# Kernel optimization log

Measured on AMD Instinct MI355X. Metric: run time of the kernel, lower is better.

Reference implementation:

```python
import jax, jax.numpy as jnp
from jax import lax

D_MODEL = 1024
BATCH = 32
SEQ = 2048
DEPTH = 2

GRID_W = 64
CTX_LEN = 256
EPS = 1e-6
POOL_WINDOWS = (2, 4, 8, 16)
POOL_GROUPS = len(POOL_WINDOWS)
POOL_GROUP_DIM = D_MODEL // 8
POOL_WIDTH = POOL_GROUPS * POOL_GROUP_DIM
SGU_HEADS = 4
SGU_HEAD_DIM = D_MODEL // 8
SGU_WIDTH = SGU_HEADS * SGU_HEAD_DIM
CHUNK = 128
AB_IN = 2 * POOL_WIDTH + 3 * SGU_WIDTH
AB_MIX = POOL_WIDTH + SGU_WIDTH
FNET_HEADS = 4
FNET_HEAD_DIM = D_MODEL // 8
FNET_WIDTH = FNET_HEADS * FNET_HEAD_DIM
MLA_HEADS = 8
QK_NOPE = 64
QK_ROPE = 32
V_DIM = 64
Q_LORA = D_MODEL // 4
KV_LORA = D_MODEL // 8
MLA_WIDTH = MLA_HEADS * V_DIM
CD_IN = 2 * FNET_WIDTH + Q_LORA + KV_LORA + QK_ROPE + MLA_WIDTH
CD_MIX = FNET_WIDTH + MLA_WIDTH
ROPE_AXIS = QK_ROPE // 2
ROPE_BASE = 10000.0
Q_BLOCK = 128
ALPHA = (2 * DEPTH) ** 0.25
BETA = (8 * DEPTH) ** -0.25
N_EVEN = (DEPTH + 1) // 2
N_ODD = DEPTH // 2


def _layer_norm(x, g, b):
    xf = x.astype(jnp.float32)
    mu = jnp.mean(xf, axis=-1, keepdims=True)
    var = jnp.mean(jnp.square(xf - mu), axis=-1, keepdims=True)
    return ((xf - mu) * lax.rsqrt(var + EPS) * g + b).astype(x.dtype)


def _rms_norm(x, g):
    xf = x.astype(jnp.float32)
    y = xf * lax.rsqrt(jnp.mean(jnp.square(xf), axis=-1, keepdims=True) + EPS)
    return (y * g).astype(x.dtype)


def _adaln(cond, w_mod, b_mod):
    m = jax.nn.silu(cond) @ w_mod + b_mod
    return jnp.split(m, 3, axis=-1)


def _post_norm(x, y, gate, g, b):
    return _layer_norm(ALPHA * x + gate * y, g, b)


def _multiscale_pool(a, pool_w, pool_scale):
    bn, L, _ = a.shape
    cs = jnp.cumsum(a.astype(jnp.float32), axis=1)
    cs = jnp.pad(cs, ((0, 0), (1, 0), (0, 0)))
    t = jnp.arange(L)
    outs = []
    for g, w in enumerate(POOL_WINDOWS):
        lo = jnp.clip(t - w // 2, 0, L)
        hi = jnp.clip(t + w - w // 2, 0, L)
        seg = cs[:, :, g * POOL_GROUP_DIM:(g + 1) * POOL_GROUP_DIM]
        s = jnp.take(seg, hi, axis=1) - jnp.take(seg, lo, axis=1)
        outs.append(s / (hi - lo).astype(jnp.float32)[None, :, None])
    pooled = jnp.concatenate(outs, axis=-1).astype(a.dtype)
    d = (pooled - a).reshape(bn, L, POOL_GROUPS, POOL_GROUP_DIM)
    y = jnp.einsum('blgc,gcd->blgd', d, pool_w).reshape(bn, L, POOL_WIDTH)
    return y * pool_scale


def _chunk_sgu(u, v, w_s, b_s):
    bn, L, _ = v.shape
    nc = L // CHUNK
    vh = v.reshape(bn, L, SGU_HEADS, SGU_HEAD_DIM).astype(jnp.float32)
    mu = jnp.mean(vh, axis=-1, keepdims=True)
    var = jnp.mean(jnp.square(vh - mu), axis=-1, keepdims=True)
    vn = ((vh - mu) * lax.rsqrt(var + EPS)).astype(v.dtype)
    vn = vn.reshape(bn, nc, CHUNK, SGU_HEADS, SGU_HEAD_DIM)
    f = jnp.einsum('hij,bnjhc->bnihc', w_s, vn) + jnp.swapaxes(b_s, 0, 1)[:, :, None]
    return u * f.reshape(bn, L, SGU_WIDTH)


def _ab_mixer(h, w_in, pool_w, pool_scale, sgu_w, sgu_b, w_out):
    z = h @ w_in
    a, ga, u, v, gb = jnp.split(z, [POOL_WIDTH, 2 * POOL_WIDTH, 2 * POOL_WIDTH + SGU_WIDTH,
                                    2 * POOL_WIDTH + 2 * SGU_WIDTH], axis=-1)
    ya = _multiscale_pool(a, pool_w, pool_scale) * jax.nn.silu(ga)
    yb = _chunk_sgu(u, v, sgu_w, sgu_b) * jax.nn.silu(gb)
    return jnp.concatenate([ya, yb], axis=-1) @ w_out


def _fourier_mix(f, w_f):
    bn, L, _ = f.shape
    fh = f.reshape(bn, L, FNET_HEADS, FNET_HEAD_DIM).astype(jnp.float32)
    spec = jnp.fft.fft2(fh, axes=(1, 3), norm="ortho").real
    return spec.astype(f.dtype).reshape(bn, L, FNET_WIDTH) @ w_f


def _axial_tables(L, dtype):
    rows = L // GRID_W
    row = jnp.repeat(jnp.arange(rows), GRID_W).astype(jnp.float32)
    col = jnp.tile(jnp.arange(GRID_W), rows).astype(jnp.float32)
    inv = ROPE_BASE ** (-jnp.arange(0, ROPE_AXIS, 2, dtype=jnp.float32) / ROPE_AXIS)
    ang_r = (row[:, None] * inv)[:, None, :]
    ang_c = (col[:, None] * inv)[:, None, :]
    return (jnp.cos(ang_r).astype(dtype), jnp.sin(ang_r).astype(dtype),
            jnp.cos(ang_c).astype(dtype), jnp.sin(ang_c).astype(dtype))


def _rotate(x, cos, sin):
    half = x.shape[-1] // 2
    x1, x2 = x[..., :half], x[..., half:]
    return jnp.concatenate([x1 * cos - x2 * sin, x1 * sin + x2 * cos], axis=-1)


def _axial_rope(x, rope):
    cos_r, sin_r, cos_c, sin_c = rope
    return jnp.concatenate([_rotate(x[..., :ROPE_AXIS], cos_r, sin_r),
                            _rotate(x[..., ROPE_AXIS:], cos_c, sin_c)], axis=-1)


def _split_cd(z):
    o1 = FNET_WIDTH
    o2 = o1 + FNET_WIDTH
    o3 = o2 + Q_LORA
    o4 = o3 + KV_LORA
    o5 = o4 + QK_ROPE
    return jnp.split(z, [o1, o2, o3, o4, o5], axis=-1)


def _mla_q(cq, q_norm, w_q_up, rope):
    bn, L, _ = cq.shape
    q = (_rms_norm(cq, q_norm) @ w_q_up).reshape(bn, L, MLA_HEADS, QK_NOPE + QK_ROPE)
    if rope is not None:
        q = jnp.concatenate([q[..., :QK_NOPE], _axial_rope(q[..., QK_NOPE:], rope)], axis=-1)
    return q


def _mla_kv(ckv, kr, kv_norm, w_kv_up, rope):
    bn, L, _ = ckv.shape
    kv = (_rms_norm(ckv, kv_norm) @ w_kv_up).reshape(bn, L, MLA_HEADS, QK_NOPE + V_DIM)
    k_nope, v = kv[..., :QK_NOPE], kv[..., QK_NOPE:]
    kr = kr[:, :, None, :]
    if rope is not None:
        kr = _axial_rope(kr, rope)
    k = jnp.concatenate([k_nope, jnp.broadcast_to(kr, (bn, L, MLA_HEADS, QK_ROPE))], axis=-1)
    return k, v


def _block_attention(q, k, v):
    bn, L, H, dk = q.shape
    nb = L // Q_BLOCK
    scale = dk ** -0.5
    qb = q.reshape(bn, nb, Q_BLOCK, H, dk).transpose(1, 0, 2, 3, 4)

    def one(qi):
        s = jnp.einsum('bqhd,bkhd->bhqk', qi, k, preferred_element_type=jnp.float32) * scale
        p = jax.nn.softmax(s, axis=-1).astype(v.dtype)
        return jnp.einsum('bhqk,bkhd->bqhd', p, v)

    o = lax.map(one, qb)
    return o.transpose(1, 0, 2, 3, 4).reshape(bn, L, H * V_DIM)


def _cd_out(f_in, f_gate, attn, d_gate, fnet_w, w_out):
    yc = _fourier_mix(f_in, fnet_w) * jax.nn.silu(f_gate)
    yd = attn * jax.nn.silu(d_gate)
    return jnp.concatenate([yc, yd], axis=-1) @ w_out


def setup_inputs(seed: int = 0) -> dict:
    key = jax.random.key(seed)
    ks = jax.random.split(key, 32)

    def nrm(k, shape, scale):
        return jax.random.normal(k, shape, jnp.float32) * scale

    D = D_MODEL
    H = MLA_HEADS
    return {
        "x": nrm(ks[0], (BATCH, SEQ, D), 1.0),
        "c": nrm(ks[1], (BATCH, D), 1.0),
        "ctx": nrm(ks[2], (BATCH, CTX_LEN, D), 1.0),
        "c_ctx": nrm(ks[3], (D,), 1.0),
        "ab_w_mod": nrm(ks[4], (N_EVEN, D, 3 * D), 0.5 * D ** -0.5),
        "ab_b_mod": nrm(ks[5], (N_EVEN, 3 * D), 0.01),
        "ab_w_in": nrm(ks[6], (N_EVEN, D, AB_IN), D ** -0.5),
        "ab_pool_w": nrm(ks[7], (N_EVEN, POOL_GROUPS, POOL_GROUP_DIM, POOL_GROUP_DIM), POOL_GROUP_DIM ** -0.5),
        "ab_pool_scale": 1.0 + nrm(ks[8], (N_EVEN, POOL_WIDTH), 0.1),
        "ab_sgu_w": nrm(ks[9], (N_EVEN, SGU_HEADS, CHUNK, CHUNK), CHUNK ** -0.5),
        "ab_sgu_b": 1.0 + nrm(ks[10], (N_EVEN, SGU_HEADS, CHUNK), 0.01),
        "ab_w_out": nrm(ks[11], (N_EVEN, AB_MIX, D), BETA * AB_MIX ** -0.5),
        "ab_ln_g": 1.0 + nrm(ks[12], (N_EVEN, D), 0.1),
        "ab_ln_b": nrm(ks[13], (N_EVEN, D), 0.01),
        "cd_w_mod": nrm(ks[14], (N_ODD, D, 3 * D), 0.5 * D ** -0.5),
        "cd_b_mod": nrm(ks[15], (N_ODD, 3 * D), 0.01),
        "cd_w_in": nrm(ks[16], (N_ODD, D, CD_IN), D ** -0.5),
        "cd_fnet_w": nrm(ks[17], (N_ODD, FNET_WIDTH, FNET_WIDTH), FNET_WIDTH ** -0.5),
        "cd_q_norm": 1.0 + nrm(ks[18], (N_ODD, Q_LORA), 0.1),
        "cd_kv_norm": 1.0 + nrm(ks[19], (N_ODD, KV_LORA), 0.1),
        "cd_w_q_up": nrm(ks[20], (N_ODD, Q_LORA, H * (QK_NOPE + QK_ROPE)), Q_LORA ** -0.5),
        "cd_w_kv_up": nrm(ks[21], (N_ODD, KV_LORA, H * (QK_NOPE + V_DIM)), KV_LORA ** -0.5),
        "cd_w_out": nrm(ks[22], (N_ODD, CD_MIX, D), BETA * CD_MIX ** -0.5),
        "cd_ln_g": 1.0 + nrm(ks[23], (N_ODD, D), 0.1),
        "cd_ln_b": nrm(ks[24], (N_ODD, D), 0.01),
    }


def reference(x, c, ctx, c_ctx,
              ab_w_mod, ab_b_mod, ab_w_in, ab_pool_w, ab_pool_scale, ab_sgu_w, ab_sgu_b,
              ab_w_out, ab_ln_g, ab_ln_b,
              cd_w_mod, cd_b_mod, cd_w_in, cd_fnet_w, cd_q_norm, cd_kv_norm, cd_w_q_up,
              cd_w_kv_up, cd_w_out, cd_ln_g, cd_ln_b):
    L = x.shape[1]
    rope = _axial_tables(L, x.dtype)
    for i in range(DEPTH):
        last = i == DEPTH - 1
        j = i // 2
        if i % 2 == 0:
            sh, sc, gt = _adaln(c, ab_w_mod[j], ab_b_mod[j])
            h = x * (1.0 + sc[:, None]) + sh[:, None]
            y = _ab_mixer(h, ab_w_in[j], ab_pool_w[j], ab_pool_scale[j], ab_sgu_w[j], ab_sgu_b[j], ab_w_out[j])
            if not last:
                csh, csc, cgt = _adaln(c_ctx, ab_w_mod[j], ab_b_mod[j])
                hc = ctx * (1.0 + csc) + csh
                yc = _ab_mixer(hc, ab_w_in[j], ab_pool_w[j], ab_pool_scale[j], ab_sgu_w[j], ab_sgu_b[j], ab_w_out[j])
                ctx = _post_norm(ctx, yc, cgt, ab_ln_g[j], ab_ln_b[j])
            x = _post_norm(x, y, gt[:, None], ab_ln_g[j], ab_ln_b[j])
        else:
            csh, csc, cgt = _adaln(c_ctx, cd_w_mod[j], cd_b_mod[j])
            hc = ctx * (1.0 + csc) + csh
            fc_in, fc_gate, cq_c, ckv_c, kr_c, dc_gate = _split_cd(hc @ cd_w_in[j])
            k_ctx, v_ctx = _mla_kv(ckv_c, kr_c, cd_kv_norm[j], cd_w_kv_up[j], None)
            sh, sc, gt = _adaln(c, cd_w_mod[j], cd_b_mod[j])
            h = x * (1.0 + sc[:, None]) + sh[:, None]
            f_in, f_gate, cq, ckv, kr, d_gate = _split_cd(h @ cd_w_in[j])
            k_lat, v_lat = _mla_kv(ckv, kr, cd_kv_norm[j], cd_w_kv_up[j], rope)
            q = _mla_q(cq, cd_q_norm[j], cd_w_q_up[j], rope)
            attn = _block_attention(q, jnp.concatenate([k_ctx, k_lat], axis=1),
                                    jnp.concatenate([v_ctx, v_lat], axis=1))
            y = _cd_out(f_in, f_gate, attn, d_gate, cd_fnet_w[j], cd_w_out[j])
            if not last:
                qc = _mla_q(cq_c, cd_q_norm[j], cd_w_q_up[j], None)
                attn_c = _block_attention(qc, k_ctx, v_ctx)
                yc = _cd_out(fc_in, fc_gate, attn_c, dc_gate, cd_fnet_w[j], cd_w_out[j])
                ctx = _post_norm(ctx, yc, cgt, cd_ln_g[j], cd_ln_b[j])
            x = _post_norm(x, y, gt[:, None], cd_ln_g[j], cd_ln_b[j])
    return x
```

## Files before the change

### kernel.hip

```cpp
#include <hip/hip_runtime.h>
#include <hip/hip_cooperative_groups.h>
namespace cg = cooperative_groups;
#include <stdint.h>
#include <cstdio>

typedef unsigned short bf16_t;
typedef _Float16 h16_t;

#define DI __device__ __forceinline__
DI float bf2f(bf16_t v) { return __uint_as_float(((unsigned)v) << 16); }
DI bf16_t f2bf(float f) { unsigned u = __float_as_uint(f); u += 0x7fffu + ((u >> 16) & 1u); return (bf16_t)(u >> 16); }
DI float silu(float x) { return x / (1.f + expf(-x)); }
DI float wave_sum(float v) {
#pragma unroll
    for (int o = 1; o < 64; o <<= 1) v += __shfl_xor(v, o);
    return v;
}

constexpr int NB = 32, SEQ = 2048, DM = 1024, CTXL = 256;
constexpr int NLAT = NB * SEQ;
constexpr int NCTX = NB * CTXL;
constexpr int NROW = NLAT + NCTX;
constexpr int ABIN = 2560, CDIN = 1952, Z1LD = 2048;
#define Z0OFF(ss, row) ((((size_t)(ss)) * NROW + (size_t)(row)) * 128)
constexpr float EPS = 1e-6f;
constexpr float ALPHA = 1.41421356237309515f;
constexpr float QSCALE = 0.10206207261596577f * 1.4426950408889634f;

constexpr size_t MiB = 1u << 20;
constexpr size_t OFF_A = 0;
constexpr size_t OFF_KR = 448 * MiB;
constexpr size_t OFF_R0C = 432 * MiB;
constexpr size_t OFF_B = 144 * MiB;
constexpr size_t OFF_ZC1 = 400 * MiB;
constexpr size_t OFF_KV = 504 * MiB;
constexpr size_t OFF_T1 = 648 * MiB;
constexpr size_t OFF_MIX1 = 792 * MiB;
constexpr size_t OFF_FT = 792 * MiB;
constexpr size_t OFF_DFT = 920 * MiB;
constexpr size_t OFF_W = 936 * MiB;
constexpr size_t OFF_WIN0 = OFF_W, OFF_WOUT0 = OFF_W + 5 * MiB, OFF_WIN1 = OFF_W + 7 * MiB, OFF_WOUT1 = OFF_W + 11 * MiB, OFF_WFN = OFF_W + 13 * MiB, OFF_WQ = OFF_W + 14 * MiB, OFF_WKV = OFF_W + 15 * MiB, OFF_WPOOL = OFF_W + 15 * MiB + 512 * 1024, OFF_WSGU = OFF_WPOOL + 128 * 1024;
constexpr size_t OFF_SMALL = 952 * MiB;
constexpr size_t OFF_MOD0 = OFF_SMALL, OFF_MOD1 = OFF_SMALL + 512 * 1024, OFF_COS = OFF_SMALL + 1024 * 1024, OFF_SIN = OFF_COS + 8192,
                 OFF_RQ = OFF_SMALL + 2 * MiB, OFF_RKV = OFF_SMALL + 3 * MiB, OFF_ROPE = OFF_SMALL + 4608 * 1024, OFF_CTL = OFF_SMALL + 5 * MiB, OFF_ST1 = OFF_SMALL + 6 * MiB;
constexpr size_t CTL_BYTES = 64 * 1024;

struct RowInfo { int b, t, L, modrow, base; };
DI RowInfo rowinfo(int row) {
    RowInfo r;
    if (row < NLAT) { r.b = row >> 11; r.t = row & 2047; r.L = SEQ; r.modrow = r.b; r.base = r.b * SEQ; }
    else { int rc = row - NLAT; r.b = rc >> 8; r.t = rc & 255; r.L = CTXL; r.modrow = 32; r.base = NLAT + r.b * CTXL; }
    return r;
}


namespace pg8 {
#define PG8_LAS __attribute__((address_space(3)))
typedef unsigned short bf16_t;
typedef short bf16x8 __attribute__((ext_vector_type(8)));
typedef float f32x4 __attribute__((ext_vector_type(4)));
typedef unsigned u32x4 __attribute__((ext_vector_type(4)));
constexpr int BM = 256, BK = 64, HALF = 128, HTB = HALF * BK * 2  , STAGE_BYTES = 8 * HTB, NXCD = 8, WGM = 8;

__host__ __device__ __forceinline__ int lds_byte(int r, int c) { const int st = (r >> 4) * 2 + (c >> 5), rr = r & 15, cc = c & 31, ob = rr * 64 + cc * 2; return st * 1024 + (ob ^ (((ob >> 9) & 1) << 5)); }
__host__ __device__ __forceinline__ void stage_rc(int b, int& R, int& C) { const int st = b / 1024, sb = b % 1024, swz = sb ^ (((sb >> 9) & 1) << 5); R = (st >> 1) * 16 + swz / 64; C = (st & 1) * 32 + (swz % 64) / 2; }
__host__ __device__ __forceinline__ int perm32(int rho) { const int n = rho >> 4, i = rho & 15; return 8 * (i >> 2) + 4 * n + (i & 3); }

struct Unit { int pm, pn; };
struct Gemm { const bf16_t* A; const bf16_t* Bt; int M, N, K, lda, ldb, pad; };

struct StaticOrder {
    int nM, nN, nwg, G, c;
    __host__ __device__ void init(int M, int N, int G_, int c_) { nM = M / BM; nN = N / BM; nwg = nM * nN; G = G_; c = c_; }
    __host__ __device__ bool next(int i, Unit& u) const {
        const long L = (long)i * G + c; if (L >= nwg) return false;
        int wgid = (int)L; { const int q = nwg / NXCD, r = nwg % NXCD, xcd = wgid % NXCD, off = wgid / NXCD; wgid = (xcd < r ? xcd * (q + 1) : r * (q + 1) + (xcd - r) * q) + off; }
        const int nig = WGM * nN, gid = wgid / nig, fm = gid * WGM, gsz = (nM - fm) < WGM ? (nM - fm) : WGM;
// ... 137 lines not shown
        if constexpr (ALIGN_EPI) { if (wr == 0) PG8_BAR; }
        if constexpr (!Epi::AFTER_DRAIN) { E(acc, cur, wr, wc, fr, fq); S.done(cur); }
        if (!has_next) break;
#pragma unroll
        for (int a = 0; a < 2; ++a)
#pragma unroll
            for (int b = 0; b < 2; ++b)
#pragma unroll
                for (int m = 0; m < 4; ++m)
#pragma unroll
                    for (int n = 0; n < 2; ++n) acc[a][b][m][n] = (f32x4){0.f, 0.f, 0.f, 0.f};
        cur = nxt; cA = nA; cB = nB; ++ui;
        if constexpr (ALIGN_EPI) { if (wr == 1) PG8_BAR; }
    }
    PG8_WAIT_V(0);
    if constexpr (!ALIGN_EPI) { if (wr == 0) PG8_BAR; }
    PG8_BAR;
    if constexpr (Epi::AFTER_DRAIN) { E.fused(acc, cur, wr, wc, fr, fq, lds, wid, lane); S.done(cur); }
#undef PG8_SA
#undef PG8_SB
#undef PG8_STAGE
#undef PG8_LDA
#undef PG8_LDB
#undef PG8_MMA
#undef PG8_WAIT_V
#undef PG8_WAIT_L
#undef PG8_BAR
#undef PG8_SCHED
}
}

namespace pg8 {
typedef _Float16 h16x2 __attribute__((ext_vector_type(2)));
DI unsigned pk_h2(float a, float b) { h16x2 t = {(_Float16)a, (_Float16)b}; return __builtin_bit_cast(unsigned, t); }
DI float silu_fast(float x) { return x * __builtin_amdgcn_rcpf(1.f + __builtin_amdgcn_exp2f(-1.4426950408889634f * x)); }

DI void rope_cs4(float pos, int n, f32x4& cs, f32x4& sn) {
    constexpr float F[8] = {0.15915494309189535f, 0.050329212104487035f, 0.015915494309189534f, 0.0050329212104487035f, 0.0015915494309189534f, 0.00050329212104487035f, 0.00015915494309189535f, 0.000050329212104487035f};
#pragma unroll
    for (int i = 0; i < 4; ++i) { const float r = pos * F[4 * n + i]; cs[i] = __builtin_amdgcn_cosf(r); sn[i] = __builtin_amdgcn_sinf(r); }
}
struct EpiZ0 {
    static constexpr bool PERM = true, AFTER_DRAIN = false;
    bf16_t* Z0;
    DI void operator()(const f32x4 (&acc)[2][2][4][2], const Unit& u, int wr, int wc, int fr, int fq) const {
        asm volatile("" : "+v"(fr), "+v"(fq));
        const int row0 = u.pm * BM + wr * 64 + fr, cw = wc * 32 + 8 * fq;
        const bool ug = u.pn >= 4 && u.pn < 8, sg = u.pn == 2 || u.pn == 3;
        const int colb = u.pn < 4 ? u.pn * BM : ug ? 1024 + 128 * (u.pn - 4) : 1536 + BM * (u.pn - 8);
#pragma unroll
        for (int ai = 0; ai < 2; ++ai)
#pragma unroll
            for (int m = 0; m < 4; ++m) {
                bf16_t* orow = Z0 + Z0OFF(colb >> 7, row0 + ai * HALF + m * 16) + cw;
                if (ug) {
                    const f32x4 u0 = acc[ai][0][m][0], u1 = acc[ai][0][m][1], g0 = acc[ai][1][m][0], g1 = acc[ai][1][m][1];
                    u32x4 w; w.x = cvt_pk_bf16(u0[0] * silu_fast(g0[0]), u0[1] * silu_fast(g0[1])); w.y = cvt_pk_bf16(u0[2] * silu_fast(g0[2]), u0[3] * silu_fast(g0[3]));
                    w.z = cvt_pk_bf16(u1[0] * silu_fast(g1[0]), u1[1] * silu_fast(g1[1])); w.w = cvt_pk_bf16(u1[2] * silu_fast(g1[2]), u1[3] * silu_fast(g1[3]));
                    *(u32x4*)orow = w;
                } else {
#pragma unroll
                    for (int bj = 0; bj < 2; ++bj) { f32x4 v0 = acc[ai][bj][m][0], v1 = acc[ai][bj][m][1];
                        if (sg) {
#pragma unroll
                            for (int i = 0; i < 4; ++i) { v0[i] = silu_fast(v0[i]); v1[i] = silu_fast(v1[i]); } }
                        u32x4 w; w.x = cvt_pk_bf16(v0[0], v0[1]); w.y = cvt_pk_bf16(v0[2], v0[3]); w.z = cvt_pk_bf16(v1[0], v1[1]); w.w = cvt_pk_bf16(v1[2], v1[3]);
                        *(u32x4*)(orow + (size_t)bj * NROW * 128) = w; }
                }
            }
    }
};
struct EpiOut0 {
    static constexpr bool PERM = true, AFTER_DRAIN = false;
    const float* x; const float* ctx; const float* MOD0; h16_t* R0; h16_t* R0C;
    DI void operator()(const f32x4 (&acc)[2][2][4][2], const Unit& u, int wr, int wc, int fr, int fq) const {
        asm volatile("" : "+v"(fr), "+v"(fq));
        const int row0 = u.pm * BM + wr * 64 + fr, col0 = u.pn * BM + wc * 32 + 8 * fq;
        const bool lat = u.pm < 256;
        const float* gate = MOD0 + (lat ? (u.pm >> 3) : 32) * 3072 + 2048 + col0;
        const float* xb = (lat ? x + (size_t)row0 * DM : ctx + (size_t)(row0 - NLAT) * DM) + col0;
        h16_t* ob = (lat ? R0 + (size_t)row0 * 2048 : R0C + (size_t)(row0 - NLAT) * DM) + col0; const size_t os = lat ? 2048 : DM;
        f32x4 gv[2][2];
#pragma unroll
        for (int bj = 0; bj < 2; ++bj)
#pragma unroll
            for (int n = 0; n < 2; ++n) gv[bj][n] = *(const f32x4*)(gate + bj * HALF + 4 * n);
        f32x4 xa[2][2][2], xc[2][2][2];
#define EO0_LOAD(X, bt) do { _Pragma("unroll") for (int mm = 0; mm < 2; ++mm) _Pragma("unroll") for (int bj = 0; bj < 2; ++bj) _Pragma("unroll") for (int n = 0; n < 2; ++n) \
            X[mm][bj][n] = *(const f32x4*)(xb + (size_t)(((bt) >> 1) * HALF + (((bt) & 1) * 2 + mm) * 16) * DM + bj * HALF + 4 * n); } while (0)
#define EO0_STORE(X, bt) do { _Pragma("unroll") for (int mm = 0; mm < 2; ++mm) _Pragma("unroll") for (int bj = 0; bj < 2; ++bj) { const int ai_ = (bt) >> 1, m_ = ((bt) & 1) * 2 + mm; \
            const f32x4 v0 = X[mm][bj][0] * ALPHA + gv[bj][0] * acc[ai_][bj][m_][0], v1 = X[mm][bj][1] * ALPHA + gv[bj][1] * acc[ai_][bj][m_][1]; \
            u32x4 w; w.x = pk_h2(v0[0], v0[1]); w.y = pk_h2(v0[2], v0[3]); w.z = pk_h2(v1[0], v1[1]); w.w = pk_h2(v1[2], v1[3]); \
            *(u32x4*)(ob + (size_t)(ai_ * HALF + m_ * 16) * os + bj * HALF) = w; } } while (0)
        EO0_LOAD(xa, 0); EO0_LOAD(xc, 1);
        EO0_STORE(xa, 0); EO0_LOAD(xa, 2);
        EO0_STORE(xc, 1); EO0_LOAD(xc, 3);
        EO0_STORE(xa, 2); EO0_STORE(xc, 3);
#undef EO0_LOAD
#undef EO0_STORE
    }
};
struct EpiRowScale {
    static constexpr bool PERM = true, AFTER_DRAIN = false;
    bf16_t* O; const float* rs; int ldc; int pad;
    DI void operator()(const f32x4 (&acc)[2][2][4][2], const Unit& u, int wr, int wc, int fr, int fq) const {
        asm volatile("" : "+v"(fr), "+v"(fq));
        const int row0 = u.pm * BM + wr * 64 + fr, col0 = u.pn * BM + wc * 32 + 8 * fq;
        f32x4 pq[2][4];
#pragma unroll
        for (int ai = 0; ai < 2; ++ai)
#pragma unroll
            for (int m = 0; m < 4; ++m) pq[ai][m] = *(const f32x4*)(rs + (size_t)(row0 + ai * HALF + m * 16) * 4);
#pragma unroll
        for (int ai = 0; ai < 2; ++ai)
#pragma unroll
            for (int m = 0; m < 4; ++m) {
                const int row = row0 + ai * HALF + m * 16; const f32x4 p4 = pq[ai][m];
                const float sc = __builtin_amdgcn_rsqf(((p4[0] + p4[1]) + (p4[2] + p4[3])) * (1.f / 128.f) + EPS);
                bf16_t* orow = O + (size_t)row * ldc + col0;
#pragma unroll
// ... 426 lines not shown
#pragma unroll
        for (int r = 0; r < 16; ++r) { const float il = __builtin_amdgcn_rcpf(wsf[32 + crow(r, hi)]); const int q = crow(r, hi);
            *(LAS bf16_t*)(ost + q * 128 + r32 * 2) = f2bf(o0[r] * il); *(LAS bf16_t*)(ost + q * 128 + 64 + r32 * 2) = f2bf(o1[r] * il); }
        v4u gvv[4];
#pragma unroll
        for (int i = 0; i < 4; ++i) gvv[i] = *(const v4u*)(Z1 + (size_t)(row0 + i * 8 + (lane >> 3)) * Z1LD + 1440 + h * 64 + (lane & 7) * 8);
#pragma unroll
        for (int i = 0; i < 4; ++i) {
            const int row = i * 8 + (lane >> 3), ch = lane & 7;
            const v4u ov = *(const LAS v4u*)(ost + row * 128 + ch * 16);
            const v4u gv = gvv[i];
            v4u w;
#pragma unroll
            for (int j = 0; j < 4; ++j) { const float a0 = __uint_as_float(ov[j] << 16), a1 = __uint_as_float(ov[j] & 0xffff0000u), g0 = __uint_as_float(gv[j] << 16), g1 = __uint_as_float(gv[j] & 0xffff0000u);
                w[j] = cvtpk(a0 * pg8::silu_fast(g0), a1 * pg8::silu_fast(g1)); }
            *(v4u*)(MIX1 + (size_t)(row0 + row) * DM + 512 + h * 64 + ch * 8) = w;
        }
        if (MODE != 0) ATT_BAR_REAL();
    }
}
}

#define XB_TMO      128
#define XB_XCNT(j)  (256  + 64 * (j))
#define XB_XSUB(j)  (1280 + 64 * (j))
#define XB_XGEN(j)  (2304 + 64 * (j))
#define XB_TOP      3328
#define XB_TOPGEN   3392
#define XCD_BAR_WORDS 3456
#define XB_SPIN_CAP (1u << 18)

__device__ __forceinline__ unsigned xb_ld(unsigned* p)              { return __hip_atomic_load(p, __ATOMIC_RELAXED, __HIP_MEMORY_SCOPE_AGENT); }
__device__ __forceinline__ unsigned xb_add(unsigned* p, unsigned v) { return __hip_atomic_fetch_add(p, v, __ATOMIC_RELAXED, __HIP_MEMORY_SCOPE_AGENT); }
__device__ __forceinline__ unsigned xb_xcc_id() { return (unsigned)__builtin_amdgcn_s_getreg((3 << 11) | 20) & 0xFu; }
#define XB_SPIN(cond, bar) do { unsigned _sp = 0; while (cond) { __builtin_amdgcn_s_sleep(1); \
    if ((++_sp & 255u) == 0u) { if (xb_ld(&(bar)[XB_TMO])) break; if (_sp > XB_SPIN_CAP) { atomicAdd(&(bar)[XB_TMO], 1u); break; } } } } while (0)

namespace mixp {
typedef short bf16x8 __attribute__((ext_vector_type(8)));
typedef short s16x4 __attribute__((ext_vector_type(4)));
typedef float f32x16 __attribute__((ext_vector_type(16)));
constexpr int WSTR = 272, XSTR = 320, ASTR = 272;
constexpr int OFF_WT = 0, OFF_X = 128 * WSTR, OFF_AH = OFF_X + 128 * XSTR, LDS_TOTAL = OFF_AH + 144 * ASTR;
DI void unpack8(const v4u& v, float (&f)[8]) {
#pragma unroll
    for (int i = 0; i < 4; ++i) { f[2 * i] = __uint_as_float(v[i] << 16); f[2 * i + 1] = __uint_as_float(v[i] & 0xffff0000u); } }
DI v4u pack8(const float (&f)[8]) { return (v4u){att::cvtpk(f[0], f[1]), att::cvtpk(f[2], f[3]), att::cvtpk(f[4], f[5]), att::cvtpk(f[6], f[7])}; }

template <bool POOL>
DI void mixer_items(LAS unsigned char* L, const int gh, const bf16_t* Z0, const float* pscale, const float* sgu_b, bf16_t* MIX0, unsigned* flag, const unsigned need, unsigned* bar) {
    int tid_ = threadIdx.x; asm volatile("" : "+v"(tid_));
    const int tid = tid_, lane = tid & 63, r32 = lane & 31, hi = lane >> 5, wid = __builtin_amdgcn_readfirstlane(tid >> 6), wr = wid >> 1, wc = wid & 1;
    const int G = gridDim.x, c = blockIdx.x;
    const int l16 = lane & 15, q4 = l16 >> 2, p4 = l16 & 3, cgrp = (lane >> 4) & 1;
    constexpr int NPRE = POOL ? 5 : 4;
    v4u pre[NPRE], gA[4];
    const int cstep = G >> 3, nchunk = NROW / 128;
#define MIX_PREFETCH(chunk_) do { const int rb_ = (chunk_) * 128; \
        if (POOL) { const RowInfo ri_ = rowinfo(rb_); \
            _Pragma("unroll") for (int i = 0; i < 5; ++i) { const int e = tid + NT * i, rr = e >> 4, ch = e & 15, t = ri_.t - 8 + rr; \
                if (e < 144 * 16 && t >= 0 && t < ri_.L) pre[i] = *(const v4u*)(Z0 + Z0OFF(gh, ri_.base + t) + ch * 8); } \
        } else { const bf16_t* vp_ = Z0 + Z0OFF(12 + gh, rb_ + (tid >> 2)) + (tid & 3) * 32; \
            _Pragma("unroll") for (int k = 0; k < 4; ++k) pre[k] = *(const v4u*)(vp_ + k * 8); } } while (0)
    int chunk = c >> 3; bool waited = false;
    if (chunk < nchunk) MIX_PREFETCH(chunk);
    for (; chunk < nchunk; chunk += cstep) {
        const int row_base = chunk * 128;
        const RowInfo ri = rowinfo(row_base);
        __syncthreads();
        if (POOL) {
#pragma unroll
            for (int i = 0; i < 5; ++i) { const int e = tid + NT * i, rr = e >> 4, ch = e & 15, t = ri.t - 8 + rr;
                if (e < 144 * 16 && t >= 0 && t < ri.L) *(LAS v4u*)(L + OFF_AH + rr * ASTR + ch * 16) = pre[i]; }
        } else {
            const int tl = tid >> 2, cq = tid & 3;
            float f[4][8]; float sm = 0.f;
#pragma unroll
            for (int k = 0; k < 4; ++k) { unpack8(pre[k], f[k]);
#pragma unroll
                for (int i = 0; i < 8; ++i) sm += f[k][i]; }
            sm += __shfl_xor(sm, 1); sm += __shfl_xor(sm, 2);
            const float mu = sm * (1.f / 128.f); float qs = 0.f;
#pragma unroll
            for (int k = 0; k < 4; ++k)
#pragma unroll
                for (int i = 0; i < 8; ++i) { f[k][i] -= mu; qs += f[k][i] * f[k][i]; }
            qs += __shfl_xor(qs, 1); qs += __shfl_xor(qs, 2);
            const float rs = rsqrtf(qs * (1.f / 128.f) + EPS);
#pragma unroll
            for (int k = 0; k < 4; ++k) {
#pragma unroll
                for (int i = 0; i < 8; ++i) f[k][i] *= rs;
                *(LAS v4u*)(L + OFF_X + tl * XSTR + (cq * 4 + k) * 16) = pack8(f[k]); }
        }
#pragma unroll
        for (int it = 0; it < 4; ++it) { const size_t grow = (size_t)row_base + 32 * wr + it * 8 + (lane >> 3); const int col = 64 * wc + (lane & 7) * 8;
            gA[it] = *(const v4u*)(Z0 + Z0OFF((POOL ? 4 : 8) + gh, grow) + col); }
        if (flag && !waited && chunk + cstep >= NLAT / 128) {
            if (threadIdx.x == 0) { XB_SPIN(xb_ld(flag) < need, bar); __builtin_amdgcn_fence(__ATOMIC_ACQUIRE, "agent"); asm volatile("s_waitcnt vmcnt(0)" ::: "memory"); }
            __syncthreads(); waited = true; }
        if (chunk + cstep < nchunk) MIX_PREFETCH(chunk + cstep);
        __syncthreads();
        if (POOL) {
            const int w = 2 << gh, ch = tid & 15, ts = (tid >> 4) * 4, t0 = ri.t;
            float acc[8];
#pragma unroll
            for (int i = 0; i < 8; ++i) acc[i] = 0.f;
            int lo = t0 + ts - (w >> 1); if (lo < 0) lo = 0; int hh = t0 + ts + (w >> 1); if (hh > ri.L) hh = ri.L;
            for (int tt = lo; tt < hh; ++tt) { float f[8]; { const v4u tv = *(const LAS v4u*)(L + OFF_AH + (tt - t0 + 8) * ASTR + ch * 16); unpack8(tv, f); }
#pragma unroll
                for (int i = 0; i < 8; ++i) acc[i] += f[i]; }
#pragma unroll
            for (int k = 0; k < 4; ++k) {
                const int t = t0 + ts + k;
                if (k) { int nlo = t - (w >> 1); if (nlo < 0) nlo = 0; int nhh = t + (w >> 1); if (nhh > ri.L) nhh = ri.L;
                    if (nhh > hh) { float f[8]; { const v4u tv = *(const LAS v4u*)(L + OFF_AH + (hh - t0 + 8) * ASTR + ch * 16); unpack8(tv, f); }
#pragma unroll
                        for (int i = 0; i < 8; ++i) acc[i] += f[i]; }
                    if (nlo > lo) { float f[8]; { const v4u tv = *(const LAS v4u*)(L + OFF_AH + (lo - t0 + 8) * ASTR + ch * 16); unpack8(tv, f); }
#pragma unroll
                        for (int i = 0; i < 8; ++i) acc[i] -= f[i]; }
                    lo = nlo; hh = nhh; }
                const float inv = 1.f / (float)(hh - lo);
                float a[8], d[8]; { const v4u tv = *(const LAS v4u*)(L + OFF_AH + (ts + k + 8) * ASTR + ch * 16); unpack8(tv, a); }
#pragma unroll
                for (int i = 0; i < 8; ++i) d[i] = acc[i] * inv - a[i];
                *(LAS v4u*)(L + OFF_X + (ts + k) * WSTR + ch * 16) = pack8(d);
            }
            __syncthreads();
        }
        f32x16 acc0, acc1;
#pragma unroll
        for (int r = 0; r < 16; ++r) { acc0[r] = 0.f; acc1[r] = 0.f; }
        if (POOL) {
            const LAS unsigned char* ap = L + OFF_X + (32 * wr + r32) * WSTR + hi * 16;
            const LAS unsigned char* bp = L + OFF_WT + (64 * wc + r32) * WSTR + hi * 16;
#pragma unroll
            for (int ks = 0; ks < 8; ++ks) {
                const bf16x8 a = *(const LAS bf16x8*)(ap + ks * 32), b0 = *(const LAS bf16x8*)(bp + ks * 32), b1 = *(const LAS bf16x8*)(bp + 32 * WSTR + ks * 32);
                acc0 = __builtin_amdgcn_mfma_f32_32x32x16_bf16(a, b0, acc0, 0, 0, 0); acc1 = __builtin_amdgcn_mfma_f32_32x32x16_bf16(a, b1, acc1, 0, 0, 0); }
        } else {
            const LAS unsigned char* ap = L + OFF_WT + (32 * wr + r32) * WSTR + hi * 16;
            const LAS unsigned char* vb = L + OFF_X + (8 * hi + q4) * XSTR + (64 * wc + 16 * cgrp + 4 * p4) * 2;
#pragma unroll
            for (int ks = 0; ks < 8; ++ks) {
                const bf16x8 a = *(const LAS bf16x8*)(ap + ks * 32);
                const LAS unsigned char* vk = vb + ks * 16 * XSTR;
                const s16x4 l0 = att::vtr(vk), h0 = att::vtr(vk + 4 * XSTR), l1 = att::vtr(vk + 64), h1 = att::vtr(vk + 4 * XSTR + 64);
                const bf16x8 b0 = {l0[0], l0[1], l0[2], l0[3], h0[0], h0[1], h0[2], h0[3]}, b1 = {l1[0], l1[1], l1[2], l1[3], h1[0], h1[1], h1[2], h1[3]};
                acc0 = __builtin_amdgcn_mfma_f32_32x32x16_bf16(a, b0, acc0, 0, 0, 0); acc1 = __builtin_amdgcn_mfma_f32_32x32x16_bf16(a, b1, acc1, 0, 0, 0); }
        }
        __syncthreads();
        LAS unsigned char* ost = L + OFF_X + wid * 4096;
#pragma unroll
        for (int r = 0; r < 16; ++r) { const int q = att::crow(r, hi);
            *(LAS bf16_t*)(ost + q * 128 + r32 * 2) = f2bf(acc0[r]); *(LAS bf16_t*)(ost + q * 128 + 64 + r32 * 2) = f2bf(acc1[r]); }
        f32x4g ps0 = {0.f, 0.f, 0.f, 0.f}, ps1 = ps0; float biasv[4] = {0.f, 0.f, 0.f, 0.f};
        if (POOL) { ps0 = *(const f32x4g*)(pscale + gh * 128 + 64 * wc + (lane & 7) * 8); ps1 = *(const f32x4g*)(pscale + gh * 128 + 64 * wc + (lane & 7) * 8 + 4); }
        else {
#pragma unroll
            for (int it = 0; it < 4; ++it) biasv[it] = sgu_b[gh * 128 + 32 * wr + it * 8 + (lane >> 3)]; }
#pragma unroll
        for (int it = 0; it < 4; ++it) {
            const int row = it * 8 + (lane >> 3), ch = lane & 7, col = 64 * wc + ch * 8;
            const size_t grow = (size_t)row_base + 32 * wr + row;
            float y[8]; { const v4u tv = *(const LAS v4u*)(ost + row * 128 + ch * 16); unpack8(tv, y); }
            float o[8];
            if (POOL) {
                float ga[8]; unpack8(gA[it], ga);
#pragma unroll
                for (int i = 0; i < 8; ++i) o[i] = y[i] * (i < 4 ? ps0[i & 3] : ps1[i & 3]) * ga[i];
                *(v4u*)(MIX0 + grow * DM + gh * 128 + col) = pack8(o);
            } else {
                float ug[8]; unpack8(gA[it], ug);
                const float bias = biasv[it];
#pragma unroll
                for (int i = 0; i < 8; ++i) o[i] = (y[i] + bias) * ug[i];
                *(v4u*)(MIX0 + grow * DM + 512 + gh * 128 + col) = pack8(o);
            }
        }
    }
#undef MIX_PREFETCH
}
DI void mixer_phase(unsigned char* lds_generic, const bf16_t* Z0, const bf16_t* WPOOL, const bf16_t* WSGU, const float* pscale, const float* sgu_b, bf16_t* MIX0, unsigned* flag, const unsigned need, unsigned* bar) {
    LAS unsigned char* L = (LAS unsigned char*)lds_generic;
    const int tid = threadIdx.x, j = blockIdx.x & 7, gh = j & 3;
    {   const bf16_t* W = (j < 4 ? WPOOL : WSGU) + gh * 16384;
        __syncthreads();
#pragma unroll
        for (int i = 0; i < 4; ++i) { const int e = tid + NT * i, row = e >> 4, ch = e & 15; *(LAS v4u*)(L + OFF_WT + row * WSTR + ch * 16) = *(const v4u*)(W + row * 128 + ch * 8); }
    }
    if (j < 4) mixer_items<true>(L, gh, Z0, pscale, sgu_b, MIX0, flag, need, bar); else mixer_items<false>(L, gh, Z0, pscale, sgu_b, MIX0, flag, need, bar);
}
}
struct XcdBarrier {
    unsigned* bar; unsigned x;
    volatile LAS unsigned* st;
};

__device__ __forceinline__ XcdBarrier xcd_barrier_post(unsigned* bar, volatile LAS unsigned* st) {
    XcdBarrier b; b.bar = bar; b.x = xb_xcc_id(); b.st = st;
    if (threadIdx.x == 0) (void)xb_add(&bar[XB_XCNT(b.x)], 1u);
    return b;
}
__device__ __forceinline__ void xcd_barrier_complete(unsigned* bar, unsigned x, unsigned& nloc, unsigned& nx) {
    const unsigned G = gridDim.x * gridDim.y * gridDim.z;
    unsigned sum, cnt, mine, sp = 0u;
    for (;;) {
        sum = 0u; cnt = 0u; mine = 0u;
#pragma unroll
        for (unsigned j = 0; j < 16; ++j) { const unsigned c = xb_ld(&bar[XB_XCNT(j)]); sum += c; cnt += (c > 0u) ? 1u : 0u; mine = (j == x) ? c : mine; }
        if (sum == G) break;
        __builtin_amdgcn_s_sleep(1);
        if ((++sp & 255u) == 0u) { if (xb_ld(&bar[XB_TMO])) break; if (sp > XB_SPIN_CAP) { atomicAdd(&bar[XB_TMO], 1u); break; } }
    }
    nloc = mine > 0u ? mine : 1u; nx = cnt > 0u ? cnt : 1u;
}

__device__ __forceinline__ void xcd_barrier(const XcdBarrier& b) {
    asm volatile("s_waitcnt vmcnt(0)" ::: "memory");
    __syncthreads();
    if (threadIdx.x == 0) {
        unsigned* bar = b.bar;
        __builtin_amdgcn_s_waitcnt(0);
        unsigned nloc = b.st[0], nx = b.st[1];
        if (nloc == 0u) { xcd_barrier_complete(bar, b.x, nloc, nx); b.st[0] = nloc; b.st[1] = nx; }
        const unsigned old = xb_add(&bar[XB_XSUB(b.x)], 1u);
        const unsigned gen = old / nloc;
        if (old + 1u == (gen + 1u) * nloc) {
            __builtin_amdgcn_fence(__ATOMIC_RELEASE, "agent");
            asm volatile("s_waitcnt vmcnt(0)" ::: "memory");
            const unsigned og = xb_add(&bar[XB_TOP], 1u);
            const unsigned tg = og / nx;
            if (og + 1u == (tg + 1u) * nx) xb_add(&bar[XB_TOPGEN], 1u);
            else XB_SPIN(xb_ld(&bar[XB_TOPGEN]) == tg, bar);
            __builtin_amdgcn_fence(__ATOMIC_ACQUIRE, "agent");
            xb_add(&bar[XB_XGEN(b.x)], 1u);
            asm volatile("s_waitcnt vmcnt(0)" ::: "memory");
        } else {
// ... 208 lines not shown
            return;
        }
        if (part & 1) {
            for (int it = gw; it < I2; it += NGW) transpose_item(cd_w_in, DM, CDIN, nullptr, WIN1, DM, scr, it, lane);
            for (int i = pb * NT + threadIdx.x; i < 96 * 1024 / 8; i += PG * NT) ((v4u*)(WIN1 + (size_t)CDIN * DM))[i] = (v4u){0u, 0u, 0u, 0u};
            if (part == 1) { __syncthreads(); return; }
        }
        for (int it = gw; it < I3 + I5 + I6; it += NGW) {
            int r = it;
            if (r < I3) { transpose_item(cd_w_out, DM, DM, nullptr, WOUT1, DM, scr, r, lane); continue; } r -= I3;
            if (r < I5) { transpose_item(cd_w_q_up, 256, 768, cd_q_norm, WQ, 256, scr, r, lane); continue; } r -= I5;
            transpose_item(cd_w_kv_up, 128, 1024, cd_kv_norm, WKV, 256, scr, r, lane);
        }
        for (int i = pb * NT + threadIdx.x; i < 1024 * 16; i += PG * NT) ((v4u*)(WKV + (size_t)(i >> 4) * 256 + 128))[i & 15] = (v4u){0u, 0u, 0u, 0u};
        for (int i = pb * NT + threadIdx.x; i < 2048 * 128; i += PG * NT) {
            const int m = i >> 7, l0 = (i & 127) * 8, grp = m >> 9, k = 2 * (m & 511) + (grp & 1); const bool sn = grp >= 2; float v[8];
#pragma unroll
            for (int j = 0; j < 8; ++j) { const int l = l0 + j; const float a = (float)((k * l) & 2047) * (1.f / 1024.f);
                v[j] = !sn ? cospif(a) : (k == 0 ? ((l & 1) ? -1.f : 1.f) : sinpif(a)); }
            ((v4u*)DFT)[i] = (v4u){pk2(v[0], v[1]), pk2(v[2], v[3]), pk2(v[4], v[5]), pk2(v[6], v[7])};
        }
        {   LAS float* colb = scr;
            for (int it = gw; it < 4 * 512; it += NGW) {
                const int h = it >> 9, n = it & 511;
                LDS_WAIT(); asm volatile("" ::: "memory");
                colb[lane] = cd_fnet_w[(size_t)(h * 128 + lane) * 512 + n]; colb[64 + lane] = cd_fnet_w[(size_t)(h * 128 + 64 + lane) * 512 + n];
                LDS_WAIT(); asm volatile("" ::: "memory");
                float a0 = 0.f, a1 = 0.f, a2 = 0.f, a3 = 0.f;
#pragma unroll 8
                for (int cc = 0; cc < 128; ++cc) { const float wv = colb[cc]; const int p0 = (lane * cc) & 127, p1 = ((64 + lane) * cc) & 127;
                    a0 += ctab[p0] * wv; a1 += ctab[p1] * wv; a2 -= ctab[128 + p0] * wv; a3 -= ctab[128 + p1] * wv; }
                bf16_t* wrow = WFN + (size_t)n * 1024 + h * 128;
                wrow[lane] = f2bf(a0 * (1.f / 512.f)); wrow[64 + lane] = f2bf(a1 * (1.f / 512.f)); wrow[512 + lane] = f2bf(a2 * (1.f / 512.f)); wrow[512 + 64 + lane] = f2bf(a3 * (1.f / 512.f));
                bf16_t* wrow2 = wrow + (size_t)512 * 1024;
                wrow2[lane] = f2bf(a0 * (1.f / 512.f)); wrow2[64 + lane] = f2bf(a1 * (1.f / 512.f)); wrow2[512 + lane] = f2bf(-a2 * (1.f / 512.f)); wrow2[512 + 64 + lane] = f2bf(-a3 * (1.f / 512.f));
            }
        }
        __syncthreads();
    };
    prep(0, bid, G);
    if (p.never) grid.sync();
    GRID_BAR();
    h0_rows(NLAT, NCTX, bid * 8 + (threadIdx.x >> 6), G * 8, x, ctx, MOD0, H0);
    for (int pm = bid; pm < 256; pm += G) {
        h0_rows(pm * 256, 256, threadIdx.x >> 6, 8, x, ctx, MOD0, H0);
        __syncthreads();
        pg8::Gemm g{H0, WIN0, NROW, ABIN, DM, DM, DM, 0}; pg8::PanelOrder10 S{pm};
        pg8::EpiZ0 E{Z0};
        pg8::gemm_phase<pg8::EpiZ0, pg8::PanelOrder10, true, true>(ldsg, g, S, E);
    }
    GRID_BAR();
    unsigned* ctxflag = (unsigned*)(ws + OFF_CTL) + 4096;
    if (G == 256) {
        const int jj = bid & 7, rank = (bid >> 3) * 4 + (jj - 4);
        const int extra = (jj >= 4 && rank < 64) ? 256 + rank : -1;
        {   pg8::Gemm g{H0, WIN0, NROW, ABIN, DM, DM, DM, 0}; pg8::CtxInOrder2 S{bid, extra};
            pg8::EpiZ0 E{Z0};
            pg8::gemm_phase<pg8::EpiZ0, pg8::CtxInOrder2, true, true>(ldsg, g, S, E); }
        asm volatile("s_waitcnt vmcnt(0)" ::: "memory");
        __syncthreads();
        if (threadIdx.x == 0) { __builtin_amdgcn_fence(__ATOMIC_RELEASE, "agent"); asm volatile("s_waitcnt vmcnt(0)" ::: "memory"); (void)xb_add(ctxflag + 64, extra >= 0 ? 2u : 1u); }
        if (jj >= 4 && rank >= 64) prep(1, rank - 64, 64);
        mixp::mixer_phase(lds_raw, Z0, WPOOL, WSGU, ab_pool_scale, ab_sgu_b, MIX0, ctxflag + 64, 320u, (unsigned*)(ws + OFF_CTL));
    } else {
        {   pg8::Gemm g{H0, WIN0, NROW, ABIN, DM, DM, DM, 0}; pg8::CtxInOrder S{G, bid};
            pg8::EpiZ0 E{Z0};
            pg8::gemm_phase<pg8::EpiZ0, pg8::CtxInOrder, true, true>(ldsg, g, S, E); }
        prep(3, bid, G);
        GRID_BAR();
        mixp::mixer_phase(lds_raw, Z0, WPOOL, WSGU, ab_pool_scale, ab_sgu_b, MIX0, nullptr, 0u, nullptr);
    }
    GRID_BAR();
    {   pg8::Gemm g{MIX0, WOUT0, NROW, DM, DM, DM, DM, 0}; pg8::CtxOutOrder S{G, bid};
        pg8::EpiOut0 E{x, ctx, MOD0, X1h, R0C};
        pg8::gemm_phase<pg8::EpiOut0, pg8::CtxOutOrder, true, true>(ldsg, g, S, E); }
    const bool early_ctx = (G == 256);
    if (early_ctx && bid < 128) {
        asm volatile("s_waitcnt vmcnt(0)" ::: "memory");
        __syncthreads();
        if (threadIdx.x == 0) { __builtin_amdgcn_fence(__ATOMIC_RELEASE, "agent"); asm volatile("s_waitcnt vmcnt(0)" ::: "memory"); (void)xb_add(ctxflag, 1u); }
    }
    for (int pm = bid; pm < 256; pm += G) {
        pg8::Gemm g{MIX0, WOUT0, NROW, DM, DM, DM, DM, 0}; pg8::PanelOrder S{pm};
        pg8::EpiOut0 E{x, ctx, MOD0, X1h, R0C};
        pg8::gemm_phase<pg8::EpiOut0, pg8::PanelOrder, true, true>(ldsg, g, S, E);
        ln0_rows(pm * 256, 256, X1h, 2048, ab_ln_g, ab_ln_b, MOD1, ST1, H1);
        __syncthreads();
    }
    if (early_ctx && bid >= 128 && bid < 160) {
        const int pc = bid - 128;
        if (threadIdx.x == 0) { unsigned* bar = (unsigned*)(ws + OFF_CTL); XB_SPIN(xb_ld(ctxflag) < 128u, bar); __builtin_amdgcn_fence(__ATOMIC_ACQUIRE, "agent"); asm volatile("s_waitcnt vmcnt(0)" ::: "memory"); }
        __syncthreads();
        ln0_rows(NLAT + pc * 256, 256, R0C - (size_t)NLAT * DM, DM, ab_ln_g, ab_ln_b, MOD1, ST1, H1);
        asm volatile("s_waitcnt vmcnt(0)" ::: "memory");
        __syncthreads();
        pg8::Gemm g{H1, WIN1, NROW, Z1LD, DM, DM, DM, 0}; pg8::CtxZ1One S{pc};
        pg8::EpiZ1 E{Z1, RQ, RKV, KR, ROPE};
        pg8::gemm_phase<pg8::EpiZ1, pg8::CtxZ1One, true, true>(ldsg, g, S, E);
    }
    if (early_ctx && bid >= 160) prep(2, bid - 160, G - 160);
    GRID_BAR();
    if (!early_ctx) {
        for (int pc = bid; pc < 32; pc += G) ln0_rows(NLAT + pc * 256, 256, R0C - (size_t)NLAT * DM, DM, ab_ln_g, ab_ln_b, MOD1, ST1, H1);
        GRID_BAR(); }
    const int vc = (G % 8 == 0) ? (bid % 8) * (G / 8) + bid / 8 : bid;
    {   pg8::Gemm g{H1, WIN1, NROW, Z1LD, DM, DM, DM, 0}; pg8::Z1Order S; S.init(G, early_ctx ? vc : bid, early_ctx ? 0 : 32);
        pg8::EpiZ1 E{Z1, RQ, RKV, KR, ROPE};
// ... 67 lines not shown
```

Measured before the change: 2.133 ms.

## Store Z0 row-major and remap mixer blocks so each XCD reads its own chunks

Z0 changes from a slab-per-128-column-group layout to a row-major layout with a 2048-column stride. The layer-0 mixer's block-to-(head, chunk) mapping is also permuted for the 256-block grid, so that blocks on the same XCD (bid & 7) work on nearby row chunks and different heads of the same rows. The aim is better L2 locality, since the pool, SGU and gate reads for a row come from the same cache lines and XCD. The ctx-rank assignment is remapped to match. The risk is that the fixed iteration count of 18 and the remapped ranks must cover every chunk exactly once.

```diff
diff --git a/kernel.hip b/kernel.hip
--- a/kernel.hip
+++ b/kernel.hip
@@ -21,8 +21,7 @@
 constexpr int NLAT = NB * SEQ;
 constexpr int NCTX = NB * CTXL;
 constexpr int NROW = NLAT + NCTX;
-constexpr int ABIN = 2560, CDIN = 1952, Z1LD = 2048;
-#define Z0OFF(ss, row) ((((size_t)(ss)) * NROW + (size_t)(row)) * 128)
+constexpr int ABIN = 2560, CDIN = 1952, Z1LD = 2048, Z0LD = 2048;
 constexpr float EPS = 1e-6f;
 constexpr float ALPHA = 1.41421356237309515f;
 constexpr float QSCALE = 0.10206207261596577f * 1.4426950408889634f;
@@ -266,7 +265,7 @@
         for (int ai = 0; ai < 2; ++ai)
 #pragma unroll
             for (int m = 0; m < 4; ++m) {
-                bf16_t* orow = Z0 + Z0OFF(colb >> 7, row0 + ai * HALF + m * 16) + cw;
+                bf16_t* orow = Z0 + (size_t)(row0 + ai * HALF + m * 16) * Z0LD + colb + cw;
                 if (ug) {
                     const f32x4 u0 = acc[ai][0][m][0], u1 = acc[ai][0][m][1], g0 = acc[ai][1][m][0], g1 = acc[ai][1][m][1];
                     u32x4 w; w.x = cvt_pk_bf16(u0[0] * silu_fast(g0[0]), u0[1] * silu_fast(g0[1])); w.y = cvt_pk_bf16(u0[2] * silu_fast(g0[2]), u0[3] * silu_fast(g0[3]));
@@ -279,7 +278,7 @@
 #pragma unroll
                             for (int i = 0; i < 4; ++i) { v0[i] = silu_fast(v0[i]); v1[i] = silu_fast(v1[i]); } }
                         u32x4 w; w.x = cvt_pk_bf16(v0[0], v0[1]); w.y = cvt_pk_bf16(v0[2], v0[3]); w.z = cvt_pk_bf16(v1[0], v1[1]); w.w = cvt_pk_bf16(v1[2], v1[3]);
-                        *(u32x4*)(orow + (size_t)bj * NROW * 128) = w; }
+                        *(u32x4*)(orow + bj * HALF) = w; }
                 }
             }
     }
@@ -812,19 +811,22 @@
     int tid_ = threadIdx.x; asm volatile("" : "+v"(tid_));
     const int tid = tid_, lane = tid & 63, r32 = lane & 31, hi = lane >> 5, wid = __builtin_amdgcn_readfirstlane(tid >> 6), wr = wid >> 1, wc = wid & 1;
     const int G = gridDim.x, c = blockIdx.x;
+    const bool xl = (G == 256); const int kq = c >> 6, xq = c & 7;
+#define MIX_CHUNK(it_) (xl ? ((((((kq + 4 * (it_)) >> 3) << 3) + xq) << 3) + ((kq + 4 * (it_)) & 7)) : ((c >> 3) + (it_) * (G >> 3)))
     const int l16 = lane & 15, q4 = l16 >> 2, p4 = l16 & 3, cgrp = (lane >> 4) & 1;
     constexpr int NPRE = POOL ? 5 : 4;
     v4u pre[NPRE], gA[4];
-    const int cstep = G >> 3, nchunk = NROW / 128;
+    const int nchunk = NROW / 128, nit = xl ? 18 : (nchunk - (c >> 3) + (G >> 3) - 1) / (G >> 3);
 #define MIX_PREFETCH(chunk_) do { const int rb_ = (chunk_) * 128; \
         if (POOL) { const RowInfo ri_ = rowinfo(rb_); \
             _Pragma("unroll") for (int i = 0; i < 5; ++i) { const int e = tid + NT * i, rr = e >> 4, ch = e & 15, t = ri_.t - 8 + rr; \
-                if (e < 144 * 16 && t >= 0 && t < ri_.L) pre[i] = *(const v4u*)(Z0 + Z0OFF(gh, ri_.base + t) + ch * 8); } \
-        } else { const bf16_t* vp_ = Z0 + Z0OFF(12 + gh, rb_ + (tid >> 2)) + (tid & 3) * 32; \
+                if (e < 144 * 16 && t >= 0 && t < ri_.L) pre[i] = *(const v4u*)(Z0 + (size_t)(ri_.base + t) * Z0LD + gh * 128 + ch * 8); } \
+        } else { const bf16_t* vp_ = Z0 + (size_t)(rb_ + (tid >> 2)) * Z0LD + 1536 + gh * 128 + (tid & 3) * 32; \
             _Pragma("unroll") for (int k = 0; k < 4; ++k) pre[k] = *(const v4u*)(vp_ + k * 8); } } while (0)
-    int chunk = c >> 3; bool waited = false;
-    if (chunk < nchunk) MIX_PREFETCH(chunk);
-    for (; chunk < nchunk; chunk += cstep) {
+    bool waited = false;
+    if (nit > 0) MIX_PREFETCH(MIX_CHUNK(0));
+    for (int it = 0; it < nit; ++it) {
+        const int chunk = MIX_CHUNK(it), nextc = MIX_CHUNK(it + 1);
         const int row_base = chunk * 128;
         const RowInfo ri = rowinfo(row_base);
         __syncthreads();
@@ -855,11 +857,11 @@
         }
 #pragma unroll
         for (int it = 0; it < 4; ++it) { const size_t grow = (size_t)row_base + 32 * wr + it * 8 + (lane >> 3); const int col = 64 * wc + (lane & 7) * 8;
-            gA[it] = *(const v4u*)(Z0 + Z0OFF((POOL ? 4 : 8) + gh, grow) + col); }
-        if (flag && !waited && chunk + cstep >= NLAT / 128) {
+            gA[it] = *(const v4u*)(Z0 + grow * Z0LD + (POOL ? 512 : 1024) + gh * 128 + col); }
+        if (flag && !waited && it + 1 < nit && nextc >= NLAT / 128) {
             if (threadIdx.x == 0) { XB_SPIN(xb_ld(flag) < need, bar); __builtin_amdgcn_fence(__ATOMIC_ACQUIRE, "agent"); asm volatile("s_waitcnt vmcnt(0)" ::: "memory"); }
             __syncthreads(); waited = true; }
-        if (chunk + cstep < nchunk) MIX_PREFETCH(chunk + cstep);
+        if (it + 1 < nit) MIX_PREFETCH(nextc);
         __syncthreads();
         if (POOL) {
             const int w = 2 << gh, ch = tid & 15, ts = (tid >> 4) * 4, t0 = ri.t;
@@ -941,10 +943,11 @@
         }
     }
 #undef MIX_PREFETCH
+#undef MIX_CHUNK
 }
 DI void mixer_phase(unsigned char* lds_generic, const bf16_t* Z0, const bf16_t* WPOOL, const bf16_t* WSGU, const float* pscale, const float* sgu_b, bf16_t* MIX0, unsigned* flag, const unsigned need, unsigned* bar) {
     LAS unsigned char* L = (LAS unsigned char*)lds_generic;
-    const int tid = threadIdx.x, j = blockIdx.x & 7, gh = j & 3;
+    const int tid = threadIdx.x, j = (gridDim.x == 256) ? (((int)blockIdx.x >> 3) & 7) : ((int)blockIdx.x & 7), gh = j & 3;
     {   const bf16_t* W = (j < 4 ? WPOOL : WSGU) + gh * 16384;
         __syncthreads();
 #pragma unroll
@@ -1259,7 +1262,7 @@
     GRID_BAR();
     unsigned* ctxflag = (unsigned*)(ws + OFF_CTL) + 4096;
     if (G == 256) {
-        const int jj = bid & 7, rank = (bid >> 3) * 4 + (jj - 4);
+        const int jj = (bid >> 3) & 7, rank = ((bid >> 6) * 4 + (jj - 4)) * 8 + (bid & 7);
         const int extra = (jj >= 4 && rank < 64) ? 256 + rank : -1;
         {   pg8::Gemm g{H0, WIN0, NROW, ABIN, DM, DM, DM, 0}; pg8::CtxInOrder2 S{bid, extra};
             pg8::EpiZ0 E{Z0};
```

Result: faster. 2.082 ms, median of 3 (-2.4%).
